# Performance work log

Hardware: AMD Instinct MI355X
Metric: run time of the kernel (lower is better)

The kernel has to match this reference:

```python
"""Hybrid bidirectional encoder trunk (Hymba-style parallel head groups) applied to two request groups with shared weights.

Inputs:
  x_prompt (BATCH, SEQ, D_MODEL), x_sample (DEC_BATCH, DEC_SEQ, D_MODEL), plus per-layer weights stacked on a leading DEPTH axis.
Outputs:
  (y_prompt (BATCH, SEQ, D_MODEL), y_sample (DEC_BATCH, DEC_SEQ, D_MODEL)).

Per layer (pre-RMSNorm, plain residual adds):
  h += 1/2 * SwiGLU_1(rms(h))
  h += W_out [ branch_rms(attn) | branch_rms(fourier) | branch_rms(conv) ],
       all three branches read slices of ONE combined input projection of rms(h)
  h += 1/2 * SwiGLU_2(rms(h))
16 learned meta tokens are prepended before layer 0 and dropped after the final RMSNorm.
"""
import math
import jax, jax.numpy as jnp
from jax import lax

D_MODEL = 1024
BATCH = 16
SEQ = 2048
DEPTH = 4
DEC_BATCH = 4
DEC_SEQ = 4096

N_META = 16
D_MIX = D_MODEL
HEAD_DIM = 64
N_Q_HEADS = 8
N_KV_HEADS = 2
Q_PER_KV = N_Q_HEADS // N_KV_HEADS
D_ATTN = N_Q_HEADS * HEAD_DIM
D_KV = N_KV_HEADS * HEAD_DIM
WINDOW = 128
BLOCK = 128
D_FOURIER = D_MIX // 4
FOURIER_GROUP = 64
N_FOURIER_GROUPS = D_FOURIER // FOURIER_GROUP
D_CONV = D_MIX - D_ATTN - D_FOURIER
CONV_WIDTH = 31
D_IN = D_ATTN + 2 * D_KV + D_FOURIER + 2 * D_CONV
D_FF = ((8 * D_MODEL // 3 + 127) // 128) * 128
EPS = 1e-6
NEG = -1e30


def rms_norm(x, g):
    xf = x.astype(jnp.float32)
    y = xf * lax.rsqrt(jnp.mean(xf * xf, axis=-1, keepdims=True) + EPS)
    return (y * g.astype(jnp.float32)).astype(x.dtype)


def swiglu(x, w_gate, w_up, w_down):
    return (jax.nn.silu(x @ w_gate) * (x @ w_up)) @ w_down


def alibi_slopes():
    i = jnp.arange(1, N_Q_HEADS + 1, dtype=jnp.float32)
    return jnp.exp2(-8.0 * i / N_Q_HEADS)


def windowed_gqa(q, k, v, sink):
    """q: (B, L, Hq, dh); k, v: (B, L, Hkv, dh); L = N_META + S. Returns (B, L, Hq*dh).
    Each query sees: the 16 meta keys (global, no distance penalty), keys with |t-s| <= WINDOW
    (ALiBi penalty), and a per-head sink logit. Banded blocks of BLOCK queries vs 3*BLOCK keys;
    the meta tokens sit at the end of a leading partial block so real-token blocks keep their boundaries."""
    B, L = q.shape[0], q.shape[1]
    lead = BLOCK - N_META
    nb = (L - N_META) // BLOCK + 1
    scale = 1.0 / math.sqrt(HEAD_DIM)
    qb = jnp.pad(q, ((0, 0), (lead, 0), (0, 0), (0, 0))).reshape(B, nb, BLOCK, N_KV_HEADS, Q_PER_KV, HEAD_DIM)

    def band(t):
        tp = jnp.pad(t, ((0, 0), (BLOCK + lead, BLOCK), (0, 0), (0, 0))).reshape(B, nb + 2, BLOCK, N_KV_HEADS, HEAD_DIM)
        return jnp.concatenate([tp[:, :-2], tp[:, 1:-1], tp[:, 2:]], axis=2)

    kb, vb = band(k), band(v)
    km, vm = k[:, :N_META], v[:, :N_META]

    qpos = (jnp.arange(nb * BLOCK) - lead).reshape(nb, BLOCK)
    kpos = jnp.arange(nb)[:, None] * BLOCK + jnp.arange(3 * BLOCK)[None, :] - BLOCK - lead
    dist = jnp.abs(qpos[:, :, None] - kpos[:, None, :])
    kvalid = (kpos >= N_META) & (kpos < L)
    valid = (dist <= WINDOW) & kvalid[:, None, :]
    slopes = alibi_slopes()
    bias = jnp.where(valid[:, None], -slopes[None, :, None, None] * dist[:, None].astype(jnp.float32), NEG)
    bias = bias.reshape(nb, N_KV_HEADS, Q_PER_KV, BLOCK, 3 * BLOCK)

    s_band = jnp.einsum('bnqhgd,bnkhd->bnhgqk', qb, kb).astype(jnp.float32) * scale + bias
    s_meta = jnp.einsum('bnqhgd,bmhd->bnhgqm', qb, km).astype(jnp.float32) * scale
    s_sink = jnp.broadcast_to(sink.astype(jnp.float32).reshape(1, 1, N_KV_HEADS, Q_PER_KV, 1, 1),
                              s_meta.shape[:-1] + (1,))
    p = jax.nn.softmax(jnp.concatenate([s_meta, s_band, s_sink], axis=-1), axis=-1)
    p_meta = p[..., :N_META].astype(v.dtype)
    p_band = p[..., N_META:N_META + 3 * BLOCK].astype(v.dtype)
    o = (jnp.einsum('bnhgqm,bmhd->bnqhgd', p_meta, vm)
         + jnp.einsum('bnhgqk,bnkhd->bnqhgd', p_band, vb))
    return o.reshape(B, nb * BLOCK, D_ATTN)[:, lead:]


def fourier_mix(u):
    """u: (B, L, D_FOURIER). Real part of the orthonormal 2-D DFT over (positions, channels) per 64-channel group."""
    B, L, _ = u.shape
    ug = u.reshape(B, L, N_FOURIER_GROUPS, FOURIER_GROUP).astype(jnp.float32)
    f = jnp.fft.fft2(ug, axes=(1, 3), norm="ortho").real
    return f.reshape(B, L, D_FOURIER).astype(u.dtype)


def conv_module(a, gate, w_dw, b_dw, ln_g, ln_b):
    """Conformer conv module body: GLU -> centred depthwise conv (31) -> LayerNorm over channels -> swish.
    a, gate: (B, L, D_CONV). The final pointwise projection is the conv slice of the shared output projection."""
    u = a * jax.nn.sigmoid(gate)
    y = lax.conv_general_dilated(u, w_dw[:, None, :], window_strides=(1,),
                                 padding=[(CONV_WIDTH // 2, CONV_WIDTH // 2)],
                                 dimension_numbers=('NWC', 'WIO', 'NWC'),
                                 feature_group_count=D_CONV) + b_dw
    yf = y.astype(jnp.float32)
    mu = jnp.mean(yf, axis=-1, keepdims=True)
    var = jnp.mean(jnp.square(yf - mu), axis=-1, keepdims=True)
    yn = (yf - mu) * lax.rsqrt(var + EPS) * ln_g.astype(jnp.float32) + ln_b.astype(jnp.float32)
    return jax.nn.silu(yn).astype(a.dtype)


def hybrid_mixer(h, w_in, w_dw, b_dw, ln_g, ln_b, sink, g_branch, w_out):
    B, L, _ = h.shape
    z = h @ w_in
    c1 = D_ATTN
    c2 = c1 + D_KV
    c3 = c2 + D_KV
    c4 = c3 + D_FOURIER
    c5 = c4 + D_CONV
    q, k, v, uf, ua, ug = jnp.split(z, [c1, c2, c3, c4, c5], axis=-1)
    o_attn = windowed_gqa(q.reshape(B, L, N_Q_HEADS, HEAD_DIM),
                          k.reshape(B, L, N_KV_HEADS, HEAD_DIM),
                          v.reshape(B, L, N_KV_HEADS, HEAD_DIM), sink)
    o_four = fourier_mix(uf)
    o_conv = conv_module(ua, ug, w_dw, b_dw, ln_g, ln_b)
    o = jnp.concatenate([
        rms_norm(o_attn, g_branch[:D_ATTN]),
        rms_norm(o_four, g_branch[D_ATTN:D_ATTN + D_FOURIER]),
        rms_norm(o_conv, g_branch[D_ATTN + D_FOURIER:]),
    ], axis=-1)
    return o @ w_out


def encoder_trunk(x, meta_tokens, ffn1_norm, ffn1_w_gate, ffn1_w_up, ffn1_w_down,
                  mix_norm, w_in, conv_w_dw, conv_b_dw, conv_ln_g, conv_ln_b, attn_sink,
                  branch_norm, w_out, ffn2_norm, ffn2_w_gate, ffn2_w_up, ffn2_w_down, final_norm):
    B = x.shape[0]
    meta = jnp.broadcast_to(meta_tokens.astype(x.dtype)[None], (B, N_META, D_MODEL))
    h = jnp.concatenate([meta, x], axis=1)
    for l in range(DEPTH):
        h = h + 0.5 * swiglu(rms_norm(h, ffn1_norm[l]), ffn1_w_gate[l], ffn1_w_up[l], ffn1_w_down[l])
        h = h + hybrid_mixer(rms_norm(h, mix_norm[l]), w_in[l], conv_w_dw[l], conv_b_dw[l],
                             conv_ln_g[l], conv_ln_b[l], attn_sink[l], branch_norm[l], w_out[l])
        h = h + 0.5 * swiglu(rms_norm(h, ffn2_norm[l]), ffn2_w_gate[l], ffn2_w_up[l], ffn2_w_down[l])
    return rms_norm(h, final_norm)[:, N_META:]


def setup_inputs(seed: int = 0) -> dict:
    key = jax.random.key(seed)
    ks = jax.random.split(key, 24)
    f32 = jnp.float32

    def nrm(k, shape, scale):
        return jax.random.normal(k, shape, f32) * scale

    def gain(k, shape):
        return 1.0 + 0.02 * jax.random.normal(k, shape, f32)

    return {
        "x_prompt": nrm(ks[0], (BATCH, SEQ, D_MODEL), 1.0),
        "x_sample": nrm(ks[1], (DEC_BATCH, DEC_SEQ, D_MODEL), 1.0),
        "meta_tokens": nrm(ks[2], (N_META, D_MODEL), 1.0),
        "ffn1_norm": gain(ks[3], (DEPTH, D_MODEL)),
        "ffn1_w_gate": nrm(ks[4], (DEPTH, D_MODEL, D_FF), D_MODEL ** -0.5),
        "ffn1_w_up": nrm(ks[5], (DEPTH, D_MODEL, D_FF), D_MODEL ** -0.5),
        "ffn1_w_down": nrm(ks[6], (DEPTH, D_FF, D_MODEL), D_FF ** -0.5),
        "mix_norm": gain(ks[7], (DEPTH, D_MODEL)),
        "w_in": nrm(ks[8], (DEPTH, D_MODEL, D_IN), D_MODEL ** -0.5),
        "conv_w_dw": nrm(ks[9], (DEPTH, CONV_WIDTH, D_CONV), CONV_WIDTH ** -0.5),
        "conv_b_dw": nrm(ks[10], (DEPTH, D_CONV), 0.01),
        "conv_ln_g": gain(ks[11], (DEPTH, D_CONV)),
        "conv_ln_b": nrm(ks[12], (DEPTH, D_CONV), 0.01),
        "attn_sink": nrm(ks[13], (DEPTH, N_Q_HEADS), 0.5),
        "branch_norm": gain(ks[14], (DEPTH, D_MIX)),
        "w_out": nrm(ks[15], (DEPTH, D_MIX, D_MODEL), D_MIX ** -0.5),
        "ffn2_norm": gain(ks[16], (DEPTH, D_MODEL)),
        "ffn2_w_gate": nrm(ks[17], (DEPTH, D_MODEL, D_FF), D_MODEL ** -0.5),
        "ffn2_w_up": nrm(ks[18], (DEPTH, D_MODEL, D_FF), D_MODEL ** -0.5),
        "ffn2_w_down": nrm(ks[19], (DEPTH, D_FF, D_MODEL), D_FF ** -0.5),
        "final_norm": gain(ks[20], (D_MODEL,)),
    }


def reference(x_prompt, x_sample, meta_tokens, ffn1_norm, ffn1_w_gate, ffn1_w_up, ffn1_w_down,
              mix_norm, w_in, conv_w_dw, conv_b_dw, conv_ln_g, conv_ln_b, attn_sink,
              branch_norm, w_out, ffn2_norm, ffn2_w_gate, ffn2_w_up, ffn2_w_down, final_norm):
    y_prompt = encoder_trunk(x_prompt, meta_tokens, ffn1_norm, ffn1_w_gate, ffn1_w_up, ffn1_w_down,
                             mix_norm, w_in, conv_w_dw, conv_b_dw, conv_ln_g, conv_ln_b, attn_sink,
                             branch_norm, w_out, ffn2_norm, ffn2_w_gate, ffn2_w_up, ffn2_w_down, final_norm)
    y_sample = encoder_trunk(x_sample, meta_tokens, ffn1_norm, ffn1_w_gate, ffn1_w_up, ffn1_w_down,
                             mix_norm, w_in, conv_w_dw, conv_b_dw, conv_ln_g, conv_ln_b, attn_sink,
                             branch_norm, w_out, ffn2_norm, ffn2_w_gate, ffn2_w_up, ffn2_w_down, final_norm)
    return (y_prompt, y_sample)
```

## Files before the change

### kernel.hip

```cpp
#include <hip/hip_runtime.h>
#include <hip/hip_cooperative_groups.h>
#include <cstdint>
#include <cstdio>
namespace cg = cooperative_groups;

#define LAS __attribute__((address_space(3)))
typedef unsigned short bf16_t;
typedef short bf16x8 __attribute__((ext_vector_type(8)));
typedef short s16x4 __attribute__((ext_vector_type(4)));
typedef float f32x4 __attribute__((ext_vector_type(4)));
typedef unsigned u32x4 __attribute__((ext_vector_type(4)));
typedef unsigned u32x2 __attribute__((ext_vector_type(2)));

constexpr int D = 1024, DFF = 2816, DEPTH = 4;
constexpr int LP = 2064, LS = 4112, NBP = 16, NBS = 4, NMETA = 16, SEQP = 2048, SEQS = 4096;
constexpr int TP = NBP * LP;
constexpr int TS = NBS * LS;
constexpr int T = TP + TS;
constexpr int MP = 49664;
constexpr int DZ = 1280;
constexpr int DIN = 1536;
constexpr int KP_P = 4224, KP_S = 8320;
constexpr int MT_P = 2304, MT_S = 4352;
constexpr int LDB_P = 2 * LP, LDB_S = 2 * LS;
// ... 92 lines not shown
#define PG8_STAGE(bufoff, gbase, voff) do { _Pragma("unroll") for (int _i = 0; _i < 2; ++_i) \
        __builtin_amdgcn_global_load_lds((const unsigned*)((const char*)(gbase) + (voff)[_i]), (LAS unsigned*)(lds + (bufoff) + ldsw + _i * 8192), 16, 0, 0); } while (0)
#define PG8_LDA(dst, b, h) do { _Pragma("unroll") for (int m = 0; m < 4; ++m) _Pragma("unroll") for (int k = 0; k < 2; ++k) dst[m][k] = *(const LAS bf16x8*)(lds + PG8_SA(b, h) + aoff + m * 2048 + k * 1024); } while (0)
#define PG8_LDB(dst, b, h) do { _Pragma("unroll") for (int n = 0; n < 2; ++n) _Pragma("unroll") for (int k = 0; k < 2; ++k) dst[n][k] = *(const LAS bf16x8*)(lds + PG8_SB(b, h) + boff + n * 2048 + k * 1024); } while (0)
#define PG8_MMA(ai, bj, At, Bt) do { __builtin_amdgcn_s_setprio(1); _Pragma("unroll") for (int m = 0; m < 4; ++m) _Pragma("unroll") for (int n = 0; n < 2; ++n) _Pragma("unroll") for (int k = 0; k < 2; ++k) \
        acc[ai][bj][m][n] = __builtin_amdgcn_mfma_f32_16x16x32_bf16(Bt[n][k], At[m][k], acc[ai][bj][m][n], 0, 0, 0); __builtin_amdgcn_s_setprio(0); } while (0)
#define PG8_WAIT_V(n) asm volatile("s_waitcnt vmcnt(" #n ")" ::: "memory")
#define PG8_WAIT_L(n) asm volatile("s_waitcnt lgkmcnt(" #n ")" ::: "memory")
#define PG8_BAR __builtin_amdgcn_s_barrier()
#define PG8_SCHED __builtin_amdgcn_sched_barrier(0)
    Unit cur, nxt; int ui = 0;
    if (!S.next(0, cur)) return;
    f32x4 acc[2][2][4][2];
#pragma unroll
    for (int a = 0; a < 2; ++a)
#pragma unroll
        for (int b = 0; b < 2; ++b)
#pragma unroll
            for (int m = 0; m < 4; ++m)
#pragma unroll
                for (int n = 0; n < 2; ++n) acc[a][b][m][n] = (f32x4){0.f, 0.f, 0.f, 0.f};
    bf16x8 At[4][2], B0[2][2], B1[2][2];
    const char* cA = (const char*)g.A + (size_t)cur.pm * tstepA; const char* cB = (const char*)g.Bt + (size_t)cur.pn * tstepB;
    PG8_STAGE(PG8_SB(0, 0), cB, voffB); PG8_STAGE(PG8_SB(0, 1), cB + hstepB, voffB); PG8_STAGE(PG8_SA(0, 0), cA, voffA); PG8_STAGE(PG8_SA(0, 1), cA + hstepA, voffA);
    if (wr == 1) PG8_BAR;
    PG8_WAIT_V(2); PG8_BAR;
    PG8_STAGE(PG8_SB(1, 0), cB + kstep, voffB); PG8_STAGE(PG8_SA(1, 0), cA + kstep, voffA); PG8_STAGE(PG8_SB(1, 1), cB + hstepB + kstep, voffB);
    PG8_WAIT_V(6); PG8_BAR;
    for (;;) {
        const bool has_next = S.next(ui + 1, nxt);
        const char* nA = has_next ? (const char*)g.A + (size_t)nxt.pm * tstepA : cA; const char* nB = has_next ? (const char*)g.Bt + (size_t)nxt.pn * tstepB : cB;
        for (int t = 0; t < nt; t += 2) {
            const bool last = (t == nt - 2);
            const char* a1 = cA + (size_t)(t + 1) * kstep;
            const char* a2 = last ? nA : cA + (size_t)(t + 2) * kstep; const char* b2 = last ? nB : cB + (size_t)(t + 2) * kstep;
            const char* a3 = a2 + kstep; const char* b3 = b2 + kstep;
            PG8_LDB(B0, 0, 0); PG8_LDB(B1, 0, 1); PG8_SCHED; PG8_LDA(At, 0, 0); PG8_STAGE(PG8_SA(1, 1), a1 + hstepA, voffA);
            PG8_WAIT_V(8); PG8_WAIT_L(0); PG8_BAR; PG8_MMA(0, 0, At, B0); PG8_MMA(0, 1, At, B1); PG8_BAR; PG8_SCHED;
            PG8_LDA(At, 0, 1); PG8_STAGE(PG8_SB(0, 0), b2, voffB); PG8_STAGE(PG8_SB(0, 1), b2 + hstepB, voffB); PG8_STAGE(PG8_SA(0, 0), a2, voffA);
            PG8_WAIT_V(8); PG8_WAIT_L(0); PG8_BAR; PG8_MMA(1, 0, At, B0); PG8_MMA(1, 1, At, B1); PG8_BAR; PG8_SCHED;
            PG8_LDB(B0, 1, 0); PG8_LDB(B1, 1, 1); PG8_SCHED; PG8_LDA(At, 1, 0); PG8_STAGE(PG8_SA(0, 1), a2 + hstepA, voffA);
            PG8_WAIT_V(8); PG8_WAIT_L(0); PG8_BAR; PG8_MMA(0, 0, At, B0); PG8_MMA(0, 1, At, B1); PG8_BAR; PG8_SCHED;
            PG8_LDA(At, 1, 1); PG8_STAGE(PG8_SB(1, 0), b3, voffB); PG8_STAGE(PG8_SB(1, 1), b3 + hstepB, voffB); PG8_STAGE(PG8_SA(1, 0), a3, voffA);
            PG8_WAIT_V(8); PG8_WAIT_L(0); PG8_BAR; PG8_MMA(1, 0, At, B0); PG8_MMA(1, 1, At, B1); PG8_BAR; PG8_SCHED;
        }
        if constexpr (ALIGN_EPI) { if (wr == 0) PG8_BAR; }
        if constexpr (!Epi::AFTER_DRAIN) { E(acc, cur, wr, wc, fr, fq); }
        if (!has_next) break;
#pragma unroll
        for (int a = 0; a < 2; ++a)
#pragma unroll
            for (int b = 0; b < 2; ++b)
#pragma unroll
                for (int m = 0; m < 4; ++m)
#pragma unroll
                    for (int n = 0; n < 2; ++n) acc[a][b][m][n] = (f32x4){0.f, 0.f, 0.f, 0.f};
        cur = nxt; cA = nA; cB = nB; ++ui;
        if constexpr (ALIGN_EPI) { if (wr == 1) PG8_BAR; }
    }
    PG8_WAIT_V(0);
    if constexpr (!ALIGN_EPI) { if (wr == 0) PG8_BAR; }
    PG8_BAR;
    if constexpr (Epi::AFTER_DRAIN) { E.fused(acc, cur, wr, wc, fr, fq, lds); }
#undef PG8_SA
#undef PG8_SB
#undef PG8_STAGE
#undef PG8_LDA
#undef PG8_LDB
#undef PG8_MMA
#undef PG8_WAIT_V
#undef PG8_WAIT_L
#undef PG8_BAR
#undef PG8_SCHED
}
}

__device__ __forceinline__ float silu_mul(float g, float u) { return g * u * __builtin_amdgcn_rcpf(1.0f + __expf(-g)); }

struct EpiSwiGLU {
    static constexpr bool PERM = true, AFTER_DRAIN = false;
    bf16_t* act; const u64* ss;
    __device__ __forceinline__ void operator()(const f32x4 (&acc)[2][2][4][2], const pg8::Unit& u, int wr, int wc, int fr, int fq) const {
        const int row0 = u.pm * 256 + wr * 64 + fr, col0 = u.pn * 128 + wc * 32 + 8 * fq;
#pragma unroll
        for (int ai = 0; ai < 2; ++ai)
#pragma unroll
            for (int m = 0; m < 4; ++m) {
                const int row = row0 + ai * 128 + m * 16; const float r = rs1024(ss[row]);
                const f32x4 g0 = acc[ai][0][m][0] * r, g1 = acc[ai][0][m][1] * r, u0 = acc[ai][1][m][0] * r, u1 = acc[ai][1][m][1] * r;
                u32x4 w;
                w.x = cvt_pk_bf16(silu_mul(g0[0], u0[0]), silu_mul(g0[1], u0[1])); w.y = cvt_pk_bf16(silu_mul(g0[2], u0[2]), silu_mul(g0[3], u0[3]));
                w.z = cvt_pk_bf16(silu_mul(g1[0], u1[0]), silu_mul(g1[1], u1[1])); w.w = cvt_pk_bf16(silu_mul(g1[2], u1[2]), silu_mul(g1[3], u1[3]));
                *(u32x4*)(act + (size_t)row * DFF + col0) = w;
            }
    }
};
struct EpiDown {
    static constexpr bool PERM = true, AFTER_DRAIN = false;
    float* H; bf16_t* HB; u64* ssn; float alpha;
    __device__ __forceinline__ void operator()(const f32x4 (&acc)[2][2][4][2], const pg8::Unit& u, int wr, int wc, int fr, int fq) const {
        const int row0 = u.pm * 256 + wr * 64 + fr, col0 = u.pn * 256 + wc * 32 + 8 * fq;
#pragma unroll
        for (int ai = 0; ai < 2; ++ai)
#pragma unroll
            for (int m = 0; m < 4; ++m) {
                const int row = row0 + ai * 128 + m * 16; float* hp = H + (size_t)row * D + col0; bf16_t* bp = HB + (size_t)row * D + col0;
                float q = 0.f;
#pragma unroll
                for (int bj = 0; bj < 2; ++bj) {
                    f32x4 a0 = *(const f32x4*)(hp + bj * 128), a1 = *(const f32x4*)(hp + bj * 128 + 4);
                    a0 = a0 + acc[ai][bj][m][0] * alpha; a1 = a1 + acc[ai][bj][m][1] * alpha;
                    *(f32x4*)(hp + bj * 128) = a0; *(f32x4*)(hp + bj * 128 + 4) = a1;
                    q += (a0[0] * a0[0] + a0[1] * a0[1]) + (a0[2] * a0[2] + a0[3] * a0[3]) + (a1[0] * a1[0] + a1[1] * a1[1]) + (a1[2] * a1[2] + a1[3] * a1[3]);
                    u32x4 w; w.x = cvt_pk_bf16(a0[0], a0[1]); w.y = cvt_pk_bf16(a0[2], a0[3]); w.z = cvt_pk_bf16(a1[0], a1[1]); w.w = cvt_pk_bf16(a1[2], a1[3]);
                    *(u32x4*)(bp + bj * 128) = w;
                }
                q = xsum_q(q);
                if (fq == 0) atomicAdd(ssn + row, ss_fix(q));
                asm volatile("" ::: "memory");
            }
    }
};
struct EpiZ {
    static constexpr bool PERM = true, AFTER_DRAIN = false;
    bf16_t* Z; const u64* ss;
    __device__ __forceinline__ void operator()(const f32x4 (&acc)[2][2][4][2], const pg8::Unit& u, int wr, int wc, int fr, int fq) const {
        const int row0 = u.pm * 256 + wr * 64 + fr, col0 = u.pn * 256 + wc * 32 + 8 * fq;
#pragma unroll
        for (int ai = 0; ai < 2; ++ai)
#pragma unroll
            for (int m = 0; m < 4; ++m) {
                const int row = row0 + ai * 128 + m * 16; const float r = rs1024(ss[row]); bf16_t* zp = Z + (size_t)row * DZ + col0;
#pragma unroll
                for (int bj = 0; bj < 2; ++bj) {
                    const f32x4 a0 = acc[ai][bj][m][0] * r, a1 = acc[ai][bj][m][1] * r;
                    u32x4 w; w.x = cvt_pk_bf16(a0[0], a0[1]); w.y = cvt_pk_bf16(a0[2], a0[3]); w.z = cvt_pk_bf16(a1[0], a1[1]); w.w = cvt_pk_bf16(a1[2], a1[3]);
                    *(u32x4*)(zp + bj * 128) = w;
                }
            }
    }
};
struct EpiPQ {
    static constexpr bool PERM = true, AFTER_DRAIN = false;
    bf16_t* PQP; bf16_t* PQS; const u64* ss;
    __device__ __forceinline__ void operator()(const f32x4 (&acc)[2][2][4][2], const pg8::Unit& u, int wr, int wc, int fr, int fq) const {
        const int ch0 = wr * 64 + fr;
#pragma unroll
        for (int bj = 0; bj < 2; ++bj) {
            const int tok = u.pn * 256 + bj * 128 + wc * 32 + 8 * fq;
            if (tok < T) {
                bf16_t* base; int L2;
                if (tok < TP) { const int b = tok / LP, s = tok - b * LP; base = PQP + (size_t)b * 256 * LDB_P + u.pm * LP + s; L2 = LDB_P; }
                else { const int tt = tok - TP, b = tt / LS, s = tt - b * LS; base = PQS + (size_t)b * 256 * LDB_S + u.pm * LS + s; L2 = LDB_S; }
                f32x4 r0, r1;
#pragma unroll
                for (int j = 0; j < 2; ++j) { const u64x2 sa = *(const u64x2*)(ss + tok + 2 * j), sb2 = *(const u64x2*)(ss + tok + 4 + 2 * j);
                    r0[2 * j] = rs1024(sa[0]); r0[2 * j + 1] = rs1024(sa[1]); r1[2 * j] = rs1024(sb2[0]); r1[2 * j + 1] = rs1024(sb2[1]); }
#pragma unroll
                for (int ai = 0; ai < 2; ++ai)
#pragma unroll
                    for (int m = 0; m < 4; ++m) {
                        const int c = ch0 + ai * 128 + m * 16;
                        const f32x4 a0 = acc[ai][bj][m][0] * r0, a1 = acc[ai][bj][m][1] * r1;
                        u32x4 w; w.x = cvt_pk_bf16(a0[0], a0[1]); w.y = cvt_pk_bf16(a0[2], a0[3]); w.z = cvt_pk_bf16(a1[0], a1[1]); w.w = cvt_pk_bf16(a1[2], a1[3]);
                        *(u32x4*)(base + (size_t)c * L2) = w;
                    }
            }
        }
    }
};
struct EpiDFT {
    static constexpr bool PERM = true, AFTER_DRAIN = true;
    bf16_t* O; int L, rowoff;
    __device__ __forceinline__ void operator()(const f32x4 (&)[2][2][4][2], const pg8::Unit&, int, int, int, int) const {}
    __device__ __forceinline__ void fused(const f32x4 (&acc)[2][2][4][2], const pg8::Unit& u, int wr, int wc, int fr, int fq, LAS unsigned char* lds) const {
        LAS float* P = (LAS float*)lds;
#pragma unroll
        for (int ai = 0; ai < 2; ++ai)
#pragma unroll
            for (int m = 0; m < 4; ++m) {
                float q = 0.f;
#pragma unroll
                for (int bj = 0; bj < 2; ++bj)
#pragma unroll
                    for (int n = 0; n < 2; ++n) { const f32x4 x = acc[ai][bj][m][n]; q += (x[0] * x[0] + x[1] * x[1]) + (x[2] * x[2] + x[3] * x[3]); }
                q = xsum_q(q);
                if (fq == 0) P[(ai * 128 + wr * 64 + m * 16 + fr) * 4 + wc] = q;
            }
        LDS_WAIT(); __builtin_amdgcn_s_barrier(); asm volatile("" ::: "memory");
#pragma unroll
        for (int ai = 0; ai < 2; ++ai)
#pragma unroll
            for (int m = 0; m < 4; ++m) {
                const int rl = ai * 128 + wr * 64 + m * 16 + fr; const f32x4 pp = *(const LAS f32x4*)(P + rl * 4);
                const float rinv = __builtin_amdgcn_rsqf(((pp[0] + pp[1]) + (pp[2] + pp[3])) * (1.0f / 256.0f) + EPS);
                const int t = u.pm * 256 + rl;
                if (t < L) {
                    bf16_t* op = O + (size_t)(rowoff + u.pn * L + t) * D + 512 + wc * 32 + 8 * fq;
#pragma unroll
                    for (int bj = 0; bj < 2; ++bj) {
                        const f32x4 a0 = acc[ai][bj][m][0] * rinv, a1 = acc[ai][bj][m][1] * rinv;
                        u32x4 w; w.x = cvt_pk_bf16(a0[0], a0[1]); w.y = cvt_pk_bf16(a0[2], a0[3]); w.z = cvt_pk_bf16(a1[0], a1[1]); w.w = cvt_pk_bf16(a1[2], a1[3]);
                        *(u32x4*)(op + bj * 128) = w;
                    }
                }
            }
        LDS_WAIT(); __builtin_amdgcn_s_barrier(); asm volatile("" ::: "memory");
    }
};

__device__ __forceinline__ void tr_item(const float* W, int ldw, int k0, int nc0, const float* gain, bf16_t* WT, int ldo, int drow0, LAS float* scr, int lane) {
#pragma unroll 8
    for (int i = 0; i < 32; ++i) { const int kk = 2 * i + (lane >> 5); const float gsc = gain ? gain[k0 + kk] : 1.0f;
        scr[kk * 33 + (lane & 31)] = W[(size_t)(k0 + kk) * ldw + nc0 + (lane & 31)] * gsc; }
    LDS_WAIT(); asm volatile("" ::: "memory");
    const int c = lane & 7;
#pragma unroll
    for (int j = 0; j < 4; ++j) { const int n = (lane >> 3) + 8 * j; const LAS float* s = scr + (8 * c) * 33 + n;
        u32x4 o; o.x = pk2(s[0 * 33], s[1 * 33]); o.y = pk2(s[2 * 33], s[3 * 33]); o.z = pk2(s[4 * 33], s[5 * 33]); o.w = pk2(s[6 * 33], s[7 * 33]);
        *(u32x4*)(WT + (size_t)(drow0 + n) * ldo + k0 + 8 * c) = o; }
    LDS_WAIT(); asm volatile("" ::: "memory");
}
__device__ __forceinline__ void wpq_item(const float* Win, const float* gain, bf16_t* WPQ, int item, LAS float* scr, int lane) {
    const int kb = item >> 4, G = (item >> 2) & 3, cq = item & 3, k0 = kb * 64;
    LAS float* tab = scr + 64 * 65;
    tab[lane] = __builtin_amdgcn_cosf((float)lane * (1.0f / 64.0f)); tab[64 + lane] = __builtin_amdgcn_sinf((float)lane * (1.0f / 64.0f));
#pragma unroll 8
    for (int i = 0; i < 64; ++i) scr[lane * 65 + i] = Win[(size_t)(k0 + i) * DIN + 768 + 64 * G + lane] * gain[k0 + i];
    LDS_WAIT(); asm volatile("" ::: "memory");
    for (int cc = 0; cc < 16; ++cc) {
        const int cp = 16 * cq + cc; float aP = 0.f, aQ = 0.f; int idx = 0;
#pragma unroll 8
        for (int c = 0; c < 64; ++c) { const float v = scr[c * 65 + lane]; aP += v * tab[idx]; aQ += v * tab[64 + idx]; idx = (idx + cp) & 63; }
        WPQ[(size_t)(64 * G + cp) * D + k0 + lane] = (bf16_t)f2bf(aP);
        WPQ[(size_t)(256 + 64 * G + cp) * D + k0 + lane] = (bf16_t)f2bf(aQ);
    }
    LDS_WAIT(); asm volatile("" ::: "memory");
}
struct WPtrs { const float *n1, *g1, *u1, *d1, *nm, *win, *nb, *wout, *n2, *g2, *u2, *d2; };
constexpr int IT_GATE = 16 * 88, IT_DOWN = 44 * 32, IT_WIN = 16 * 40, IT_WPQ = 256, IT_WOUT = 16 * 32;
// ... 130 lines not shown
        q = xsum_q(q);
        if (g == 0) red[h * 64 + 16 * qi + lq] = q;
    }
    __syncthreads();
#pragma unroll
    for (int qi = 0; qi < 4; ++qi) {
        float tot = 0.f;
#pragma unroll
        for (int hh = 0; hh < 8; ++hh) tot += red[hh * 64 + 16 * qi + lq];
        const float rinv = __builtin_amdgcn_rsqf(tot * (1.0f / 512.0f) + EPS);
        const int t = t0 + 16 * qi + lq;
        if (t < L) {
            bf16_t* op = O + (size_t)(row0 + t) * D + h * 64 + 4 * g;
#pragma unroll
            for (int dt = 0; dt < 4; ++dt) { const f32x4 x = Oa[qi][dt] * rinv; u32x2 w; w.x = cvt_pk_bf16(x[0], x[1]); w.y = cvt_pk_bf16(x[2], x[3]); *(u32x2*)(op + 16 * dt) = w; }
        }
    }
}

__device__ __forceinline__ void conv_unit(LAS unsigned char* lds, const bf16_t* Z, bf16_t* O, const float (&w)[31], float bias, const f32x4 lng, const f32x4 lnb, int b, int qt, int tid) {
    LAS float* U = (LAS float*)lds;
    int L, row0; if (b < NBP) { L = LP; row0 = b * LP; } else { L = LS; row0 = TP + (b - NBP) * LS; }
    const int t0 = qt * 64;
    for (int p = tid; p < 94 * 32; p += 512) {
        const int tt = p >> 5, c8 = p & 31, s = t0 - 15 + tt;
        f32x4 o0 = (f32x4){0.f, 0.f, 0.f, 0.f}, o1 = o0;
        if (s >= 0 && s < L) {
            const bf16_t* rp = Z + (size_t)(row0 + s) * DZ + 768 + c8 * 8;
            const u32x4 a = *(const u32x4*)rp, gg = *(const u32x4*)(rp + 256);
#pragma unroll
            for (int e = 0; e < 4; ++e) {
                const float a_lo = bf_lo(a[e]), a_hi = bf_hi(a[e]), g_lo = bf_lo(gg[e]), g_hi = bf_hi(gg[e]);
                const float v_lo = a_lo * __builtin_amdgcn_rcpf(1.0f + __expf(-g_lo)), v_hi = a_hi * __builtin_amdgcn_rcpf(1.0f + __expf(-g_hi));
                if (e < 2) { o0[2 * e] = v_lo; o0[2 * e + 1] = v_hi; } else { o1[2 * (e - 2)] = v_lo; o1[2 * (e - 2) + 1] = v_hi; }
            }
        }
        *(LAS f32x4*)(U + tt * 256 + c8 * 8) = o0; *(LAS f32x4*)(U + tt * 256 + c8 * 8 + 4) = o1;
    }
    __syncthreads();
    const int c = tid & 255, half = tid >> 8;
    float y[32];
#pragma unroll
    for (int grp = 0; grp < 4; ++grp) {
        const int base = 32 * half + 8 * grp; float in[38];
#pragma unroll
        for (int i = 0; i < 38; ++i) in[i] = U[(base + i) * 256 + c];
#pragma unroll
        for (int o = 0; o < 8; ++o) { float a = bias;
#pragma unroll
            for (int j = 0; j < 31; ++j) a += w[j] * in[o + j];
            y[grp * 8 + o] = a; }
    }
    __syncthreads();
#pragma unroll
    for (int i = 0; i < 32; ++i) U[(32 * half + i) * 256 + c] = y[i];
    __syncthreads();
    const int lane = tid & 63, wv = tid >> 6;
    for (int k = 0; k < 8; ++k) {
        const int tl = 8 * wv + k, s = t0 + tl;
        f32x4 v = *(const LAS f32x4*)(U + tl * 256 + 4 * lane);
        const float mu = wave_sum((v[0] + v[1]) + (v[2] + v[3])) * (1.0f / 256.0f);
        v = v - mu;
        const float var = wave_sum((v[0] * v[0] + v[1] * v[1]) + (v[2] * v[2] + v[3] * v[3])) * (1.0f / 256.0f);
        const float rstd = __builtin_amdgcn_rsqf(var + EPS);
        f32x4 yn = v * rstd * lng + lnb;
#pragma unroll
        for (int e = 0; e < 4; ++e) yn[e] = yn[e] * __builtin_amdgcn_rcpf(1.0f + __expf(-yn[e]));
        const float ssq = wave_sum((yn[0] * yn[0] + yn[1] * yn[1]) + (yn[2] * yn[2] + yn[3] * yn[3]));
        const float rinv = __builtin_amdgcn_rsqf(ssq * (1.0f / 256.0f) + EPS);
        if (s < L) { u32x2 wq; wq.x = cvt_pk_bf16(yn[0] * rinv, yn[1] * rinv); wq.y = cvt_pk_bf16(yn[2] * rinv, yn[3] * rinv);
            *(u32x2*)(O + (size_t)(row0 + s) * D + 768 + 4 * lane) = wq; }
    }
    __syncthreads();
}


#define XB_TMO      128
#define XB_XCNT(j)  (256  + 64 * (j))
#define XB_XSUB(j)  (1280 + 64 * (j))
#define XB_XGEN(j)  (2304 + 64 * (j))
#define XB_TOP      3328
#define XB_TOPGEN   3392
#define XB_SPIN_CAP (1u << 20)
__device__ __forceinline__ unsigned xb_ld(unsigned* p)              { return __hip_atomic_load(p, __ATOMIC_RELAXED, __HIP_MEMORY_SCOPE_AGENT); }
__device__ __forceinline__ unsigned xb_add(unsigned* p, unsigned v) { return __hip_atomic_fetch_add(p, v, __ATOMIC_RELAXED, __HIP_MEMORY_SCOPE_AGENT); }
__device__ __forceinline__ unsigned xb_xcc_id() { return (unsigned)__builtin_amdgcn_s_getreg((3 << 11) | 20) & 0xFu; }
#define XB_SPIN(cond, bar) do { unsigned _sp = 0; while (cond) { __builtin_amdgcn_s_sleep(1); \
    if ((++_sp & 255u) == 0u) { if (xb_ld(&(bar)[XB_TMO])) break; if (_sp > XB_SPIN_CAP) { atomicAdd(&(bar)[XB_TMO], 1u); break; } } } } while (0)
__device__ __forceinline__ void xcd_barrier_complete(unsigned* bar, unsigned x, unsigned& nloc, unsigned& nx) {
    const unsigned G = gridDim.x * gridDim.y * gridDim.z;
    unsigned sum, cnt, mine, sp = 0u;
    for (;;) {
        sum = 0u; cnt = 0u; mine = 0u;
#pragma unroll
        for (unsigned j = 0; j < 16; ++j) { const unsigned c = xb_ld(&bar[XB_XCNT(j)]); sum += c; cnt += (c > 0u) ? 1u : 0u; mine = (j == x) ? c : mine; }
        if (sum == G) break;
        __builtin_amdgcn_s_sleep(1);
        if ((++sp & 255u) == 0u) { if (xb_ld(&bar[XB_TMO])) break; if (sp > XB_SPIN_CAP) { atomicAdd(&bar[XB_TMO], 1u); break; } }
    }
    nloc = mine > 0u ? mine : 1u; nx = cnt > 0u ? cnt : 1u;
}
__device__ __forceinline__ void xcd_barrier(unsigned* bar, volatile LAS unsigned* st) {
    asm volatile("s_waitcnt vmcnt(0)" ::: "memory");
    __syncthreads();
    if (threadIdx.x == 0) {
        const unsigned x = xb_xcc_id();
        __builtin_amdgcn_s_waitcnt(0);
        unsigned nloc = st[0], nx = st[1];
        if (nloc == 0u) { xcd_barrier_complete(bar, x, nloc, nx); st[0] = nloc; st[1] = nx; }
        const unsigned old = xb_add(&bar[XB_XSUB(x)], 1u);
        const unsigned gen = old / nloc;
        if (old + 1u == (gen + 1u) * nloc) {
            __builtin_amdgcn_fence(__ATOMIC_RELEASE, "agent");
            asm volatile("s_waitcnt vmcnt(0)" ::: "memory");
            const unsigned og = xb_add(&bar[XB_TOP], 1u);
            const unsigned tg = og / nx;
            if (og + 1u == (tg + 1u) * nx) xb_add(&bar[XB_TOPGEN], 1u);
            else XB_SPIN(xb_ld(&bar[XB_TOPGEN]) == tg, bar);
            __builtin_amdgcn_fence(__ATOMIC_ACQUIRE, "agent");
            xb_add(&bar[XB_XGEN(x)], 1u);
            asm volatile("s_waitcnt vmcnt(0)" ::: "memory");
        } else {
            XB_SPIN(xb_ld(&bar[XB_XGEN(x)]) == gen, bar);
            __builtin_amdgcn_fence(__ATOMIC_ACQUIRE, "agent");
            asm volatile("s_waitcnt vmcnt(0)" ::: "memory");
        }
    }
    __syncthreads();
}

struct Args { const float* in[21]; float* out; unsigned char* ws; };
constexpr int N_ATT_UNITS = NBP * 33 + NBS * 65;
__device__ __forceinline__ void unit_decode(int u, int& b, int& qt) { if (u < NBP * 33) { b = u / 33; qt = u - b * 33; } else { const int r = u - NBP * 33; b = NBP + r / 65; qt = r - (r / 65) * 65; } }

typedef const __attribute__((address_space(4))) Args* ArgsP;
#define PHASE_BEGIN \
    ArgsP ap = ap0; asm volatile("" : "+s"(ap)); \
    int tid = threadIdx.x; asm volatile("" : "+v"(tid)); \
    const int lane = tid & 63, wave = __builtin_amdgcn_readfirstlane(tid >> 6); \
    const int G = gridDim.x, bid = blockIdx.x, gw = bid * NWAVES + wave, NGW = G * NWAVES; \
    unsigned char* ws = ap->ws; unsigned char* dob = (unsigned char*)ap->out; \
    (void)lane; (void)gw; (void)NGW; (void)ws; (void)dob;
#define P_H ((float*)(ws + WS_H))
#define P_HB ((bf16_t*)(dob + DO_HB))
#define P_ACT ((bf16_t*)(ws + WS_ACT))
#define P_Z ((bf16_t*)(ws + WS_Z))
#define P_O ((bf16_t*)(ws + WS_O))
#define P_PQP ((bf16_t*)(ws + WS_PQ))
#define P_PQS ((bf16_t*)(ws + WS_PQ_S))
#define P_SS(i) ((u64*)(ws + WS_SS) + (size_t)(i) * MP)
#define GRID_SYNC() do { ArgsP ap_ = ap0; asm volatile("" : "+s"(ap_)); xcd_barrier((unsigned*)(ap_->ws + WS_BAR), (volatile LAS unsigned*)(lds + LDS_MISC)); } while (0)

__global__ void __launch_bounds__(512, 2) mega_fwd(Args a_unused) {
    extern __shared__ __attribute__((aligned(16))) unsigned char lds_raw[];
    cg::grid_group grid = cg::this_grid();
    LAS unsigned char* lds = (LAS unsigned char*)lds_raw;
    const ArgsP ap0 = (ArgsP)__builtin_amdgcn_kernarg_segment_ptr();
    if (threadIdx.x < 2) ((volatile LAS unsigned*)(lds + LDS_MISC))[threadIdx.x] = 0u;
    if (threadIdx.x == 0) (void)xb_add((unsigned*)(ap0->ws + WS_BAR) + XB_XCNT(xb_xcc_id()), 1u);

    {
        PHASE_BEGIN
        u64* SS = P_SS(0); float* H = P_H; bf16_t* HB = P_HB;
        LAS float* scr = (LAS float*)(lds + wave * 18432);
        { const size_t n4 = (size_t)12 * MP / 2; f32x4* p = (f32x4*)(SS + MP);
          for (size_t i = (size_t)bid * 512 + tid; i < n4; i += (size_t)G * 512) p[i] = (f32x4){0.f, 0.f, 0.f, 0.f};
          if (bid == 0) for (int i = tid; i < 1024; i += 512) ((unsigned*)(ws + WS_GUARD))[i] = 0u; }
        { const float* xp = ap->in[0]; const float* xs = ap->in[1]; const float* meta = ap->in[2];
        for (int row = gw; row < MP; row += NGW) {
            f32x4 v[4]; float s = 0.f;
            if (row < T) {
                int b, sq; const float* xb;
                if (row < TP) { b = row / LP; sq = row - b * LP; xb = xp + (size_t)b * SEQP * D; } else { const int r = row - TP; b = r / LS; sq = r - b * LS; xb = xs + (size_t)b * SEQS * D; }
                const float* src = sq < NMETA ? meta + (size_t)sq * D : xb + (size_t)(sq - NMETA) * D;
#pragma unroll
                for (int j = 0; j < 4; ++j) { v[j] = *(const f32x4*)(src + 256 * j + 4 * lane); s += (v[j][0] * v[j][0] + v[j][1] * v[j][1]) + (v[j][2] * v[j][2] + v[j][3] * v[j][3]); }
            } else {
#pragma unroll
                for (int j = 0; j < 4; ++j) v[j] = (f32x4){0.f, 0.f, 0.f, 0.f};
            }
            s = wave_sum(s);
#pragma unroll
            for (int j = 0; j < 4; ++j) { *(f32x4*)(H + (size_t)row * D + 256 * j + 4 * lane) = v[j];
                u32x2 w; w.x = cvt_pk_bf16(v[j][0], v[j][1]); w.y = cvt_pk_bf16(v[j][2], v[j][3]); *(u32x2*)(HB + (size_t)row * D + 256 * j + 4 * lane) = w; }
            if (lane == 0) SS[row] = ss_fix(s);
        } }
        {
            bf16_t* TABP = (bf16_t*)(dob + DO_TABP); bf16_t* TABS = (bf16_t*)(dob + DO_TABS);
            const int NP_P = MT_P * (KP_P / 8), NP_S = MT_S * (KP_S / 8);
            for (int p = bid * 512 + tid; p < NP_P + NP_S; p += G * 512) {
                int L, t, k0; bf16_t* dst; float nrm, invL;
                if (p < NP_P) { L = LP; t = p / (KP_P / 8); k0 = (p - t * (KP_P / 8)) * 8; dst = TABP + (size_t)t * KP_P + k0; nrm = 0.00275140752f  ; invL = 1.0f / 2064.0f; }
                else { const int q = p - NP_P; L = LS; t = q / (KP_S / 8); k0 = (q - t * (KP_S / 8)) * 8; dst = TABS + (size_t)t * KP_S + k0; nrm = 0.00194931588f  ; invL = 1.0f / 4112.0f; }
                float vv[8];
                if (t >= L || k0 >= 2 * L) {
#pragma unroll
                    for (int i = 0; i < 8; ++i) vv[i] = 0.f;
                } else {
                    const bool is_sin = k0 >= L; const int kk0 = is_sin ? k0 - L : k0;
                    int mm = (int)(((long long)t * kk0) % L);
#pragma unroll
                    for (int i = 0; i < 8; ++i) { const float fr = (float)mm * invL;
                        vv[i] = is_sin ? -__builtin_amdgcn_sinf(fr) * nrm : __builtin_amdgcn_cosf(fr) * nrm;
                        mm += t; if (mm >= L) mm -= L; }
                }
                u32x4 w; w.x = pk2(vv[0], vv[1]); w.y = pk2(vv[2], vv[3]); w.z = pk2(vv[4], vv[5]); w.w = pk2(vv[6], vv[7]);
                *(u32x4*)dst = w;
            }
        }
        { WPtrs w; w.n1 = ap->in[3]; w.g1 = ap->in[4]; w.u1 = ap->in[5]; w.d1 = ap->in[6]; w.nm = ap->in[7]; w.win = ap->in[8];
          w.nb = nullptr; w.wout = nullptr; w.n2 = nullptr; w.g2 = nullptr; w.u2 = nullptr; w.d2 = nullptr;
          for (int it = gw; it < IT_SETA; it += NGW) wconv_setA(w, ws, it, scr, lane); }
    }
    __syncthreads(); grid.sync();

#pragma unroll 1
    for (int l = 0; l < DEPTH; ++l) {
        { PHASE_BEGIN
          pg8::Gemm g{P_HB, (const bf16_t*)(ws + WS_WG1), D, D, D}; pg8::StaticOrder S; S.init(MP, 2 * DFF, G, bid);
          EpiSwiGLU E{P_ACT, P_SS(3 * l)}; pg8::gemm_phase<EpiSwiGLU, true>(lds, g, S, E); }
        GRID_SYNC();
        { PHASE_BEGIN
          pg8::Gemm g{P_ACT, (const bf16_t*)(ws + WS_WD1), DFF, DFF, DFF}; pg8::StaticOrder S; S.init(MP, D, G, bid);
          EpiDown E{P_H, P_HB, P_SS(3 * l + 1), 0.5f}; pg8::gemm_phase<EpiDown, true>(lds, g, S, E); }
        GRID_SYNC();
        { PHASE_BEGIN
          pg8::Gemm g{P_HB, (const bf16_t*)(ws + WS_WIN), D, D, D}; pg8::StaticOrder S; S.init(MP, DZ, G, bid);
          EpiZ E{P_Z, P_SS(3 * l + 1)}; pg8::gemm_phase<EpiZ, true>(lds, g, S, E); }
        __syncthreads();
        { PHASE_BEGIN
          pg8::Gemm g{(const bf16_t*)(ws + WS_WPQ), P_HB, D, D, D}; pg8::StaticOrder S; S.init(512, MP, G, bid);
          EpiPQ E{P_PQP, P_PQS, P_SS(3 * l + 1)}; pg8::gemm_phase<EpiPQ, true>(lds, g, S, E); }
        GRID_SYNC();
#ifndef SKIP_ATT
        { PHASE_BEGIN
          const float* sink_l = ap->in[13] + l * 8; const bf16_t* Z = P_Z; bf16_t* O = P_O;
          for (int u = bid; u < N_ATT_UNITS; u += G) { int b, qt; unit_decode(u, b, qt); attn_unit(lds, Z, O, sink_l, b, qt, tid); }
        }
        __syncthreads();
#endif
#ifndef SKIP_CONV
        { PHASE_BEGIN
          const bf16_t* Z = P_Z; bf16_t* O = P_O;
          const int c = tid & 255; float w[31];
          const float* wdw = ap->in[9] + (size_t)l * 31 * 256;
#pragma unroll
          for (int j = 0; j < 31; ++j) w[j] = wdw[j * 256 + c];
          const float bias = ap->in[10][l * 256 + c];
          const f32x4 lng = *(const f32x4*)(ap->in[11] + l * 256 + 4 * lane), lnb = *(const f32x4*)(ap->in[12] + l * 256 + 4 * lane);
          for (int u = (G - 1 - bid); u < N_ATT_UNITS; u += G) { int b, qt; unit_decode(u, b, qt); conv_unit(lds, Z, O, w, bias, lng, lnb, b, qt, tid); }
        }
        __syncthreads();
#endif
        { PHASE_BEGIN
          LAS float* scr = (LAS float*)(lds + wave * 18432);
          WPtrs w;
          w.nb = ap->in[14] + (size_t)l * D; w.wout = ap->in[15] + (size_t)l * D * D; w.n2 = ap->in[16] + (size_t)l * D;
          w.g2 = ap->in[17] + (size_t)l * D * DFF; w.u2 = ap->in[18] + (size_t)l * D * DFF; w.d2 = ap->in[19] + (size_t)l * D * DFF;
          const int ln = l + 1 < DEPTH ? l + 1 : l;
          w.n1 = ap->in[3] + (size_t)ln * D; w.g1 = ap->in[4] + (size_t)ln * D * DFF; w.u1 = ap->in[5] + (size_t)ln * D * DFF; w.d1 = ap->in[6] + (size_t)ln * D * DFF;
          w.nm = ap->in[7] + (size_t)ln * D; w.win = ap->in[8] + (size_t)ln * D * DIN;
          for (int it = gw; it < IT_SETB; it += NGW) wconv_setB(w, ws, it, scr, lane);
          if (l + 1 < DEPTH) for (int it = gw; it < IT_SETA; it += NGW) wconv_setA(w, ws, it, scr, lane);
        }
        GRID_SYNC();
        { PHASE_BEGIN
          pg8::Gemm g{(const bf16_t*)(dob + DO_TABP), P_PQP, KP_P, LDB_P, KP_P}; pg8::StaticOrder S; S.init(MT_P, NBP * 256, G, bid);
          EpiDFT E{P_O, LP, 0}; pg8::gemm_phase<EpiDFT, false>(lds, g, S, E); }
        __syncthreads();
        { PHASE_BEGIN
          pg8::Gemm g{(const bf16_t*)(dob + DO_TABS), P_PQS, KP_S, LDB_S, KP_S}; pg8::StaticOrder S; S.init(MT_S, NBS * 256, G, (bid + G - 144) % G);
          EpiDFT E{P_O, LS, TP}; pg8::gemm_phase<EpiDFT, false>(lds, g, S, E); }
        GRID_SYNC();
        { PHASE_BEGIN
          pg8::Gemm g{P_O, (const bf16_t*)(ws + WS_WOUT), D, D, D}; pg8::StaticOrder S; S.init(MP, D, G, bid);
          EpiDown E{P_H, P_HB, P_SS(3 * l + 2), 1.0f}; pg8::gemm_phase<EpiDown, true>(lds, g, S, E); }
        GRID_SYNC();
        { PHASE_BEGIN
          pg8::Gemm g{P_HB, (const bf16_t*)(ws + WS_WG2), D, D, D}; pg8::StaticOrder S; S.init(MP, 2 * DFF, G, bid);
          EpiSwiGLU E{P_ACT, P_SS(3 * l + 2)}; pg8::gemm_phase<EpiSwiGLU, true>(lds, g, S, E); }
        GRID_SYNC();
        { PHASE_BEGIN
          pg8::Gemm g{P_ACT, (const bf16_t*)(ws + WS_WD2), DFF, DFF, DFF}; pg8::StaticOrder S; S.init(MP, D, G, bid);
          EpiDown E{P_H, P_HB, P_SS(3 * l + 3), 0.5f}; pg8::gemm_phase<EpiDown, true>(lds, g, S, E); }
        GRID_SYNC();
    }
    {
        PHASE_BEGIN
        const float* fn = ap->in[20]; const float* H = P_H; float* outp = ap->out;
        f32x4 gn[4];
#pragma unroll
        for (int j = 0; j < 4; ++j) gn[j] = *(const f32x4*)(fn + 256 * j + 4 * lane);
        const int NR = NBP * SEQP + NBS * SEQS;
        for (int r = gw; r < NR; r += NGW) {
            int row;
            if (r < NBP * SEQP) { const int b = r / SEQP, s = r - b * SEQP; row = b * LP + NMETA + s; } else { const int q = r - NBP * SEQP, b = q / SEQS, s = q - b * SEQS; row = TP + b * LS + NMETA + s; }
            f32x4 v[4]; float s2 = 0.f;
#pragma unroll
            for (int j = 0; j < 4; ++j) { v[j] = *(const f32x4*)(H + (size_t)row * D + 256 * j + 4 * lane); s2 += (v[j][0] * v[j][0] + v[j][1] * v[j][1]) + (v[j][2] * v[j][2] + v[j][3] * v[j][3]); }
            const float rr = rs1024f(wave_sum(s2));
#pragma unroll
            for (int j = 0; j < 4; ++j) *(f32x4*)(outp + (size_t)r * D + 256 * j + 4 * lane) = v[j] * rr * gn[j];
        }
    }
}

extern "C" void kernel_launch(void* const* d_in, const int* in_sizes, int n_in, void* d_out, int out_size, void* d_ws, size_t ws_size, hipStream_t stream) {
    static int grid = 0;
    if (grid == 0) {
        int dev = 0, cus = 0, per_cu = 0;
        (void)hipGetDevice(&dev);
        (void)hipDeviceGetAttribute(&cus, hipDeviceAttributeMultiprocessorCount, dev);
        (void)hipFuncSetAttribute((const void*)mega_fwd, hipFuncAttributeMaxDynamicSharedMemorySize, LDS_BYTES);
        (void)hipOccupancyMaxActiveBlocksPerMultiprocessor(&per_cu, (const void*)mega_fwd, 512, LDS_BYTES);
        if (per_cu < 1) per_cu = 1;
        grid = cus * 1;
        if (ws_size < WS_END) { fprintf(stderr, "kernel_launch: workspace too small: %zu < %zu\n", ws_size, (size_t)WS_END); }
    }
    (void)hipMemsetAsync((char*)d_ws + WS_BAR, 0, WS_BAR_BYTES, stream);
    Args a{};
    for (int i = 0; i < 21; ++i) a.in[i] = (const float*)d_in[i];
    a.out = (float*)d_out; a.ws = (unsigned char*)d_ws;
    void* args[] = {&a};
    hipError_t e = hipLaunchCooperativeKernel((const void*)mega_fwd, dim3(grid), dim3(512), args, LDS_BYTES, stream);
    if (e != hipSuccess) fprintf(stderr, "cooperative launch failed: %s (grid %d)\n", hipGetErrorString(e), grid);
}
```

Before: 11.09 ms.

## Merge DFT phase into attention/conv phase, add dynamic work queues, prefetch epilogue loads

Moves the two Fourier-branch DFT GEMM phases ahead of attention and conv in the same grid-sync interval, removing one grid-wide barrier per layer. Attention and conv units are now handed out by global atomic counters, with attention taken in reverse order, instead of being statically strided across blocks. This is meant to balance load after the uneven DFT work. The GEMM epilogues hoist the row sum-of-squares loads and software-pipeline the residual H loads two rows ahead. The atomic counters must be zero at launch, and the diff shows no reset for them, so correctness across repeated calls depends on code outside it.

```diff
diff --git a/kernel.hip b/kernel.hip
--- a/kernel.hip
+++ b/kernel.hip
@@ -198,11 +198,14 @@
     bf16_t* act; const u64* ss;
     __device__ __forceinline__ void operator()(const f32x4 (&acc)[2][2][4][2], const pg8::Unit& u, int wr, int wc, int fr, int fq) const {
         const int row0 = u.pm * 256 + wr * 64 + fr, col0 = u.pn * 128 + wc * 32 + 8 * fq;
+        u64 sv[8];
+#pragma unroll
+        for (int i = 0; i < 8; ++i) sv[i] = ss[row0 + (i >> 2) * 128 + (i & 3) * 16];
 #pragma unroll
         for (int ai = 0; ai < 2; ++ai)
 #pragma unroll
             for (int m = 0; m < 4; ++m) {
-                const int row = row0 + ai * 128 + m * 16; const float r = rs1024(ss[row]);
+                const int row = row0 + ai * 128 + m * 16; const float r = rs1024(sv[ai * 4 + m]);
                 const f32x4 g0 = acc[ai][0][m][0] * r, g1 = acc[ai][0][m][1] * r, u0 = acc[ai][1][m][0] * r, u1 = acc[ai][1][m][1] * r;
                 u32x4 w;
                 w.x = cvt_pk_bf16(silu_mul(g0[0], u0[0]), silu_mul(g0[1], u0[1])); w.y = cvt_pk_bf16(silu_mul(g0[2], u0[2]), silu_mul(g0[3], u0[3]));
@@ -216,25 +219,32 @@
     float* H; bf16_t* HB; u64* ssn; float alpha;
     __device__ __forceinline__ void operator()(const f32x4 (&acc)[2][2][4][2], const pg8::Unit& u, int wr, int wc, int fr, int fq) const {
         const int row0 = u.pm * 256 + wr * 64 + fr, col0 = u.pn * 256 + wc * 32 + 8 * fq;
-#pragma unroll
-        for (int ai = 0; ai < 2; ++ai)
-#pragma unroll
-            for (int m = 0; m < 4; ++m) {
-                const int row = row0 + ai * 128 + m * 16; float* hp = H + (size_t)row * D + col0; bf16_t* bp = HB + (size_t)row * D + col0;
-                float q = 0.f;
-#pragma unroll
-                for (int bj = 0; bj < 2; ++bj) {
-                    f32x4 a0 = *(const f32x4*)(hp + bj * 128), a1 = *(const f32x4*)(hp + bj * 128 + 4);
-                    a0 = a0 + acc[ai][bj][m][0] * alpha; a1 = a1 + acc[ai][bj][m][1] * alpha;
-                    *(f32x4*)(hp + bj * 128) = a0; *(f32x4*)(hp + bj * 128 + 4) = a1;
-                    q += (a0[0] * a0[0] + a0[1] * a0[1]) + (a0[2] * a0[2] + a0[3] * a0[3]) + (a1[0] * a1[0] + a1[1] * a1[1]) + (a1[2] * a1[2] + a1[3] * a1[3]);
-                    u32x4 w; w.x = cvt_pk_bf16(a0[0], a0[1]); w.y = cvt_pk_bf16(a0[2], a0[3]); w.z = cvt_pk_bf16(a1[0], a1[1]); w.w = cvt_pk_bf16(a1[2], a1[3]);
-                    *(u32x4*)(bp + bj * 128) = w;
-                }
-                q = xsum_q(q);
-                if (fq == 0) atomicAdd(ssn + row, ss_fix(q));
-                asm volatile("" ::: "memory");
-            }
+        f32x4 hv[2][4];
+#define ED_LOAD(slot, i) do { const float* hp_ = H + (size_t)(row0 + ((i) >> 2) * 128 + ((i) & 3) * 16) * D + col0; \
+            hv[slot][0] = *(const f32x4*)(hp_); hv[slot][1] = *(const f32x4*)(hp_ + 4); hv[slot][2] = *(const f32x4*)(hp_ + 128); hv[slot][3] = *(const f32x4*)(hp_ + 132); } while (0)
+        ED_LOAD(0, 0); ED_LOAD(1, 1);
+#pragma unroll
+        for (int i = 0; i < 8; ++i) {
+            const int ai = i >> 2, m = i & 3, sl = i & 1;
+            const int row = row0 + ai * 128 + m * 16; float* hp = H + (size_t)row * D + col0; bf16_t* bp = HB + (size_t)row * D + col0;
+            float q = 0.f;
+            f32x4 a0[2], a1[2];
+#pragma unroll
+            for (int bj = 0; bj < 2; ++bj) {
+                a0[bj] = hv[sl][2 * bj] + acc[ai][bj][m][0] * alpha; a1[bj] = hv[sl][2 * bj + 1] + acc[ai][bj][m][1] * alpha;
+            }
+            if (i + 2 < 8) ED_LOAD(sl, i + 2);
+#pragma unroll
+            for (int bj = 0; bj < 2; ++bj) {
+                *(f32x4*)(hp + bj * 128) = a0[bj]; *(f32x4*)(hp + bj * 128 + 4) = a1[bj];
+                q += (a0[bj][0] * a0[bj][0] + a0[bj][1] * a0[bj][1]) + (a0[bj][2] * a0[bj][2] + a0[bj][3] * a0[bj][3]) + (a1[bj][0] * a1[bj][0] + a1[bj][1] * a1[bj][1]) + (a1[bj][2] * a1[bj][2] + a1[bj][3] * a1[bj][3]);
+                u32x4 w; w.x = cvt_pk_bf16(a0[bj][0], a0[bj][1]); w.y = cvt_pk_bf16(a0[bj][2], a0[bj][3]); w.z = cvt_pk_bf16(a1[bj][0], a1[bj][1]); w.w = cvt_pk_bf16(a1[bj][2], a1[bj][3]);
+                *(u32x4*)(bp + bj * 128) = w;
+            }
+            q = xsum_q(q);
+            if (fq == 0) atomicAdd(ssn + row, ss_fix(q));
+        }
+#undef ED_LOAD
     }
 };
 struct EpiZ {
@@ -242,11 +252,14 @@
     bf16_t* Z; const u64* ss;
     __device__ __forceinline__ void operator()(const f32x4 (&acc)[2][2][4][2], const pg8::Unit& u, int wr, int wc, int fr, int fq) const {
         const int row0 = u.pm * 256 + wr * 64 + fr, col0 = u.pn * 256 + wc * 32 + 8 * fq;
+        u64 sv[8];
+#pragma unroll
+        for (int i = 0; i < 8; ++i) sv[i] = ss[row0 + (i >> 2) * 128 + (i & 3) * 16];
 #pragma unroll
         for (int ai = 0; ai < 2; ++ai)
 #pragma unroll
             for (int m = 0; m < 4; ++m) {
-                const int row = row0 + ai * 128 + m * 16; const float r = rs1024(ss[row]); bf16_t* zp = Z + (size_t)row * DZ + col0;
+                const int row = row0 + ai * 128 + m * 16; const float r = rs1024(sv[ai * 4 + m]); bf16_t* zp = Z + (size_t)row * DZ + col0;
 #pragma unroll
                 for (int bj = 0; bj < 2; ++bj) {
                     const f32x4 a0 = acc[ai][bj][m][0] * r, a1 = acc[ai][bj][m][1] * r;
@@ -261,17 +274,22 @@
     bf16_t* PQP; bf16_t* PQS; const u64* ss;
     __device__ __forceinline__ void operator()(const f32x4 (&acc)[2][2][4][2], const pg8::Unit& u, int wr, int wc, int fr, int fq) const {
         const int ch0 = wr * 64 + fr;
+        const int tokb = u.pn * 256 + wc * 32 + 8 * fq;
+        u64x2 sv[2][4];
+#pragma unroll
+        for (int bj = 0; bj < 2; ++bj)
+#pragma unroll
+            for (int j = 0; j < 4; ++j) sv[bj][j] = *(const u64x2*)(ss + tokb + bj * 128 + 2 * j);
 #pragma unroll
         for (int bj = 0; bj < 2; ++bj) {
-            const int tok = u.pn * 256 + bj * 128 + wc * 32 + 8 * fq;
+            const int tok = tokb + bj * 128;
             if (tok < T) {
                 bf16_t* base; int L2;
                 if (tok < TP) { const int b = tok / LP, s = tok - b * LP; base = PQP + (size_t)b * 256 * LDB_P + u.pm * LP + s; L2 = LDB_P; }
                 else { const int tt = tok - TP, b = tt / LS, s = tt - b * LS; base = PQS + (size_t)b * 256 * LDB_S + u.pm * LS + s; L2 = LDB_S; }
                 f32x4 r0, r1;
 #pragma unroll
-                for (int j = 0; j < 2; ++j) { const u64x2 sa = *(const u64x2*)(ss + tok + 2 * j), sb2 = *(const u64x2*)(ss + tok + 4 + 2 * j);
-                    r0[2 * j] = rs1024(sa[0]); r0[2 * j + 1] = rs1024(sa[1]); r1[2 * j] = rs1024(sb2[0]); r1[2 * j + 1] = rs1024(sb2[1]); }
+                for (int j = 0; j < 2; ++j) { r0[2 * j] = rs1024(sv[bj][j][0]); r0[2 * j + 1] = rs1024(sv[bj][j][1]); r1[2 * j] = rs1024(sv[bj][2 + j][0]); r1[2 * j + 1] = rs1024(sv[bj][2 + j][1]); }
 #pragma unroll
                 for (int ai = 0; ai < 2; ++ai)
 #pragma unroll
@@ -568,6 +586,7 @@
 #define XB_TOP      3328
 #define XB_TOPGEN   3392
 #define XB_SPIN_CAP (1u << 20)
+#define WQ_WORD(k) (3584 + 64 * (k))
 __device__ __forceinline__ unsigned xb_ld(unsigned* p)              { return __hip_atomic_load(p, __ATOMIC_RELAXED, __HIP_MEMORY_SCOPE_AGENT); }
 __device__ __forceinline__ unsigned xb_add(unsigned* p, unsigned v) { return __hip_atomic_fetch_add(p, v, __ATOMIC_RELAXED, __HIP_MEMORY_SCOPE_AGENT); }
 __device__ __forceinline__ unsigned xb_xcc_id() { return (unsigned)__builtin_amdgcn_s_getreg((3 << 11) | 20) & 0xFu; }
@@ -718,10 +737,27 @@
           pg8::Gemm g{(const bf16_t*)(ws + WS_WPQ), P_HB, D, D, D}; pg8::StaticOrder S; S.init(512, MP, G, bid);
           EpiPQ E{P_PQP, P_PQS, P_SS(3 * l + 1)}; pg8::gemm_phase<EpiPQ, true>(lds, g, S, E); }
         GRID_SYNC();
+        { PHASE_BEGIN
+          pg8::Gemm g{(const bf16_t*)(dob + DO_TABS), P_PQS, KP_S, LDB_S, KP_S}; pg8::StaticOrder S; S.init(MT_S, NBS * 256, G, bid);
+          EpiDFT E{P_O, LS, TP}; pg8::gemm_phase<EpiDFT, false>(lds, g, S, E); }
+        __syncthreads();
+        { PHASE_BEGIN
+          pg8::Gemm g{(const bf16_t*)(dob + DO_TABP), P_PQP, KP_P, LDB_P, KP_P}; pg8::StaticOrder S; S.init(MT_P, NBP * 256, G, (bid + G - 68) % G);
+          EpiDFT E{P_O, LP, 0}; pg8::gemm_phase<EpiDFT, false>(lds, g, S, E); }
+        __syncthreads();
 #ifndef SKIP_ATT
         { PHASE_BEGIN
           const float* sink_l = ap->in[13] + l * 8; const bf16_t* Z = P_Z; bf16_t* O = P_O;
-          for (int u = bid; u < N_ATT_UNITS; u += G) { int b, qt; unit_decode(u, b, qt); attn_unit(lds, Z, O, sink_l, b, qt, tid); }
+          unsigned* cnt = (unsigned*)(ws + WS_BAR) + WQ_WORD(2 * l);
+          volatile LAS unsigned* qw = (volatile LAS unsigned*)(lds + LDS_MISC + 16);
+          for (;;) {
+              __syncthreads();
+              if (tid == 0) qw[0] = xb_add(cnt, 1u);
+              __syncthreads();
+              const int u = (int)qw[0];
+              if (u >= N_ATT_UNITS) break;
+              int b, qt; unit_decode(N_ATT_UNITS - 1 - u, b, qt); attn_unit(lds, Z, O, sink_l, b, qt, tid);
+          }
         }
         __syncthreads();
 #endif
@@ -734,7 +770,16 @@
           for (int j = 0; j < 31; ++j) w[j] = wdw[j * 256 + c];
           const float bias = ap->in[10][l * 256 + c];
           const f32x4 lng = *(const f32x4*)(ap->in[11] + l * 256 + 4 * lane), lnb = *(const f32x4*)(ap->in[12] + l * 256 + 4 * lane);
-          for (int u = (G - 1 - bid); u < N_ATT_UNITS; u += G) { int b, qt; unit_decode(u, b, qt); conv_unit(lds, Z, O, w, bias, lng, lnb, b, qt, tid); }
+          unsigned* cnt = (unsigned*)(ws + WS_BAR) + WQ_WORD(2 * l + 1);
+          volatile LAS unsigned* qw = (volatile LAS unsigned*)(lds + LDS_MISC + 16);
+          for (;;) {
+              __syncthreads();
+              if (tid == 0) qw[0] = xb_add(cnt, 1u);
+              __syncthreads();
+              const int u = (int)qw[0];
+              if (u >= N_ATT_UNITS) break;
+              int b, qt; unit_decode(u, b, qt); conv_unit(lds, Z, O, w, bias, lng, lnb, b, qt, tid);
+          }
         }
         __syncthreads();
 #endif
@@ -749,14 +794,6 @@
           for (int it = gw; it < IT_SETB; it += NGW) wconv_setB(w, ws, it, scr, lane);
           if (l + 1 < DEPTH) for (int it = gw; it < IT_SETA; it += NGW) wconv_setA(w, ws, it, scr, lane);
         }
-        GRID_SYNC();
-        { PHASE_BEGIN
-          pg8::Gemm g{(const bf16_t*)(dob + DO_TABP), P_PQP, KP_P, LDB_P, KP_P}; pg8::StaticOrder S; S.init(MT_P, NBP * 256, G, bid);
-          EpiDFT E{P_O, LP, 0}; pg8::gemm_phase<EpiDFT, false>(lds, g, S, E); }
-        __syncthreads();
-        { PHASE_BEGIN
-          pg8::Gemm g{(const bf16_t*)(dob + DO_TABS), P_PQS, KP_S, LDB_S, KP_S}; pg8::StaticOrder S; S.init(MT_S, NBS * 256, G, (bid + G - 144) % G);
-          EpiDFT E{P_O, LS, TP}; pg8::gemm_phase<EpiDFT, false>(lds, g, S, E); }
         GRID_SYNC();
         { PHASE_BEGIN
           pg8::Gemm g{P_O, (const bf16_t*)(ws + WS_WOUT), D, D, D}; pg8::StaticOrder S; S.init(MP, D, G, bid);
```

Measured after the change: 10.72 ms. 1.03x faster.
